# Optimization experiments

Hardware: AMD Instinct MI355X
Metric: run time of the kernel (lower is better)

## Reference

```python
"""Hybrid bidirectional encoder block (1 layer), parallel head groups (Hymba-style).

The mixing sub-layer has one pre-RMSNorm, one combined input projection and one output
projection. The mixing width D_INNER = D_MODEL is split into two head groups:
  * group A (512 ch): 4 bidirectional mLSTM heads (head dim 128), chunkwise-parallel,
    exponential input gate, sigmoid forget gate, running-max stabiliser; one forward and
    one backward scan with separate i/f gate columns, the two directions summed.
  * group B (512 ch): bidirectional Hyena order-2 operator. Implicit per-channel filters of
    length L = SEQ are produced by an FFN with sine activations over sinusoidal position
    features times an exponential-decay window. The forward and backward filters are
    separate outputs, joined into one two-sided kernel and applied by FFT with zero padding
    to 2L. The gates come from width-3 centred convolved projections.
Each group output is RMS-normalised per head / channel group, then the groups are
concatenated and passed through a single output projection. The channel mixer is a dense
squared-ReLU MLP. Both sub-layers use sandwich RMSNorm (pre and post); the post-norm output
is added to the residual.

Inputs : x (BATCH, SEQ, D_MODEL) float32 plus parameters (see setup_inputs).
Output : (BATCH, SEQ, D_MODEL).
"""
import math
import jax, jax.numpy as jnp
from jax import lax

D_MODEL = 1024
BATCH = 4
SEQ = 4096
DEPTH = 1

D_INNER = D_MODEL
M_WIDTH = D_INNER // 2
M_HEADS = 4
M_HEAD_DIM = M_WIDTH // M_HEADS
H_WIDTH = D_INNER - M_WIDTH
H_GROUPS = 8
HYENA_ORDER = 2
N_DIR = 2
CHUNK = 128
FILTER_EMB = 33
FILTER_HIDDEN = 64
N_SIN = 3
DECAY_TARGET = 1e-2
FAST_DECAY_PCT = 0.3
SLOW_DECAY_PCT = 1.5
D_FF = 4 * D_MODEL
N_GATE = 2 * N_DIR * M_HEADS
EPS = 1e-6

OFF_MQ = 0
OFF_MK = OFF_MQ + M_WIDTH
OFF_HV = OFF_MK + M_WIDTH
OFF_HX1 = OFF_HV + H_WIDTH
OFF_HX2 = OFF_HX1 + H_WIDTH
N_CONV = OFF_HX2 + H_WIDTH
OFF_MV = N_CONV
OFF_MO = OFF_MV + M_WIDTH
OFF_GATE = OFF_MO + M_WIDTH
N_IN = OFF_GATE + N_GATE


def rms_norm(x, w):
    xf = x.astype(jnp.float32)
    y = xf * lax.rsqrt(jnp.mean(xf * xf, axis=-1, keepdims=True) + EPS)
    return (y * w.astype(jnp.float32)).astype(x.dtype)


def short_conv3(u, w, b):
    up = jnp.pad(u, ((0, 0), (1, 1), (0, 0)))
    return up[:, :-2] * w[0] + up[:, 1:-1] * w[1] + up[:, 2:] * w[2] + b


def mlstm_chunkwise(q, k, v, log_i, log_f):
    """One-direction stabilised mLSTM. q,k,v (B,H,S,D) f32; log_i, log_f (B,H,S).
    Returns (B,H,S,D) = (C_t q_t) / max(|n_t . q_t|, 1)."""
    B, H, S, D = q.shape
    L = CHUNK
    NC = S // L
    qc = q.reshape(B, H, NC, L, D)
    kc = k.reshape(B, H, NC, L, D)
    vc = v.reshape(B, H, NC, L, D)
    li = log_i.reshape(B, H, NC, L)
    bcum = jnp.cumsum(log_f.reshape(B, H, NC, L), axis=-1)
    g = bcum[..., -1]
    a = g[..., None] - bcum + li

    def step(carry, xs):
        C, n, m = carry
        k_c, v_c, a_c, g_c = xs
        m_new = jnp.maximum(g_c + m, jnp.max(a_c, axis=-1))
        decay = jnp.exp(g_c + m - m_new)
        w = jnp.exp(a_c - m_new[..., None])
        C_new = decay[..., None, None] * C + jnp.einsum('bhl,bhld,bhle->bhde', w, k_c, v_c)
        n_new = decay[..., None] * n + jnp.einsum('bhl,bhld->bhd', w, k_c)
        return (C_new, n_new, m_new), (C, n, m)

    init = (jnp.zeros((B, H, D, D), jnp.float32),
            jnp.zeros((B, H, D), jnp.float32),
            jnp.zeros((B, H), jnp.float32))
    xs = (jnp.moveaxis(kc, 2, 0), jnp.moveaxis(vc, 2, 0),
          jnp.moveaxis(a, 2, 0), jnp.moveaxis(g, 2, 0))
    _, (C_s, n_s, m_s) = lax.scan(step, init, xs)
    C_s = jnp.moveaxis(C_s, 0, 2)
    n_s = jnp.moveaxis(n_s, 0, 2)
    m_s = jnp.moveaxis(m_s, 0, 2)

    causal = jnp.tril(jnp.ones((L, L), dtype=bool))
    dmat = bcum[..., :, None] - bcum[..., None, :] + li[..., None, :]
    dmat = jnp.where(causal, dmat, -jnp.inf)
    inter_log = bcum + m_s[..., None]
    m_t = jnp.maximum(inter_log, jnp.max(dmat, axis=-1))
    wts = jnp.exp(dmat - m_t[..., None])
    s_qk = jnp.einsum('bhctd,bhcsd->bhcts', qc, kc) * wts
    inter_scale = jnp.exp(inter_log - m_t)
    num = (jnp.einsum('bhcts,bhcse->bhcte', s_qk, vc)
           + inter_scale[..., None] * jnp.einsum('bhctd,bhcde->bhcte', qc, C_s))
    den = s_qk.sum(-1) + inter_scale * jnp.einsum('bhctd,bhcd->bhct', qc, n_s)
    h = num / jnp.maximum(jnp.abs(den), jnp.exp(-m_t))[..., None]
    return h.reshape(B, H, S, D)


def hyena_filters(L, w1, b1, w2, b2, w3, b3, w4, freq):
    """Implicit filters (L, N_DIR, HYENA_ORDER, H_WIDTH) from positions 0..L-1."""
    bands = (FILTER_EMB - 1) // 2
    t = jnp.linspace(0.0, 1.0, L, dtype=jnp.float32)[:, None]
    t_resc = jnp.arange(L, dtype=jnp.float32)[:, None]
    ang = 2.0 * math.pi * t_resc / L
    f = jnp.linspace(1e-4, bands - 1, bands, dtype=jnp.float32)[None, :]
    z = jnp.concatenate([t, jnp.cos(f * ang), -jnp.sin(f * ang)], axis=-1)
    fr = freq.astype(jnp.float32)
    h = jnp.sin(fr[0] * (z @ w1.astype(jnp.float32) + b1.astype(jnp.float32)))
    h = jnp.sin(fr[1] * (h @ w2.astype(jnp.float32) + b2.astype(jnp.float32)))
    h = jnp.sin(fr[2] * (h @ w3.astype(jnp.float32) + b3.astype(jnp.float32)))
    h = (h @ w4.astype(jnp.float32)).reshape(L, N_DIR, HYENA_ORDER, H_WIDTH)
    max_decay = math.log(DECAY_TARGET) / FAST_DECAY_PCT
    min_decay = math.log(DECAY_TARGET) / SLOW_DECAY_PCT
    deltas = jnp.linspace(min_decay, max_decay, H_WIDTH, dtype=jnp.float32)
    window = jnp.exp(-t[:, :, None, None] * jnp.abs(deltas))
    return h * window


def two_sided_fft_conv(u, k_fwd, k_bwd, bias):
    """y_t = sum_{s<=t} k_fwd[t-s] u_s + sum_{s>t} k_bwd[s-t] u_s + bias*u_t.
    u (B,S,C) f32; k_fwd,k_bwd (S,C)."""
    S = u.shape[1]
    kern = jnp.concatenate([k_fwd, jnp.zeros_like(k_fwd[:1]), k_bwd[:0:-1]], axis=0)
    K = jnp.fft.rfft(kern, axis=0)
    U = jnp.fft.rfft(u, n=2 * S, axis=1)
    y = jnp.fft.irfft(U * K[None], n=2 * S, axis=1)[:, :S]
    return y + u * bias


def group_rms(u, n_groups, w):
    B, S, C = u.shape
    ug = u.reshape(B, S, n_groups, C // n_groups)
    ug = ug * lax.rsqrt(jnp.mean(ug * ug, axis=-1, keepdims=True) + EPS)
    return ug.reshape(B, S, C) * w.astype(jnp.float32)


def setup_inputs(seed: int = 0) -> dict:
    key = jax.random.key(seed)
    ks = jax.random.split(key, 32)
    f32 = jnp.float32
    nrm = lambda k, shape, scale: jax.random.normal(k, shape, f32) * scale
    gain = lambda k, n: 1.0 + 0.05 * jax.random.normal(k, (n,), f32)
    i_bias = nrm(ks[6], (M_HEADS,), 0.1)
    f_bias = jnp.linspace(3.0, 6.0, M_HEADS, dtype=f32) + nrm(ks[7], (M_HEADS,), 0.1)
    i_bias_b = nrm(ks[8], (M_HEADS,), 0.1)
    f_bias_b = jnp.linspace(3.0, 6.0, M_HEADS, dtype=f32) + nrm(ks[9], (M_HEADS,), 0.1)
    return {
        "x": jax.random.normal(ks[0], (BATCH, SEQ, D_MODEL), f32),
        "norm_mix_pre": gain(ks[1], D_MODEL),
        "norm_mix_post": gain(ks[2], D_MODEL),
        "norm_mlp_pre": gain(ks[3], D_MODEL),
        "norm_mlp_post": gain(ks[4], D_MODEL),
        "w_in": nrm(ks[5], (D_MODEL, N_IN), D_MODEL ** -0.5),
        "b_gates": jnp.concatenate([i_bias, f_bias, i_bias_b, f_bias_b]),
        "conv_w": nrm(ks[10], (3, N_CONV), 3 ** -0.5),
        "conv_b": nrm(ks[11], (N_CONV,), 0.02),
        "mlstm_norm_w": gain(ks[12], M_WIDTH),
        "hyena_norm_w": gain(ks[13], H_WIDTH),
        "filt_w1": nrm(ks[14], (FILTER_EMB, FILTER_HIDDEN), FILTER_EMB ** -0.5),
        "filt_b1": nrm(ks[15], (FILTER_HIDDEN,), 0.02),
        "filt_w2": nrm(ks[16], (FILTER_HIDDEN, FILTER_HIDDEN), FILTER_HIDDEN ** -0.5),
        "filt_b2": nrm(ks[17], (FILTER_HIDDEN,), 0.02),
        "filt_w3": nrm(ks[18], (FILTER_HIDDEN, FILTER_HIDDEN), FILTER_HIDDEN ** -0.5),
        "filt_b3": nrm(ks[19], (FILTER_HIDDEN,), 0.02),
        "filt_w4": nrm(ks[20], (FILTER_HIDDEN, N_DIR * HYENA_ORDER * H_WIDTH), FILTER_HIDDEN ** -0.5),
        "filt_freq": 1.0 + 0.05 * jax.random.normal(ks[21], (N_SIN, FILTER_HIDDEN), f32),
        "filt_bias": nrm(ks[22], (HYENA_ORDER, H_WIDTH), 0.1),
        "w_out": nrm(ks[23], (D_INNER, D_MODEL), D_INNER ** -0.5),
        "w_mlp_in": nrm(ks[24], (D_MODEL, D_FF), D_MODEL ** -0.5),
        "w_mlp_out": nrm(ks[25], (D_FF, D_MODEL), D_FF ** -0.5),
    }


def reference(x, norm_mix_pre, norm_mix_post, norm_mlp_pre, norm_mlp_post, w_in, b_gates,
              conv_w, conv_b, mlstm_norm_w, hyena_norm_w, filt_w1, filt_b1, filt_w2, filt_b2,
              filt_w3, filt_b3, filt_w4, filt_freq, filt_bias, w_out, w_mlp_in, w_mlp_out):
    B, S, _ = x.shape
    f32 = jnp.float32
    for _layer in range(DEPTH):
        hn = rms_norm(x, norm_mix_pre)
        proj = (hn @ w_in).astype(f32)
        cv = short_conv3(proj[..., :N_CONV], conv_w.astype(f32), conv_b.astype(f32))

        def heads(u):
            return u.reshape(B, S, M_HEADS, M_HEAD_DIM).transpose(0, 2, 1, 3)
        q = heads(jax.nn.silu(cv[..., OFF_MQ:OFF_MQ + M_WIDTH]))
        k = heads(jax.nn.silu(cv[..., OFF_MK:OFF_MK + M_WIDTH])) * (M_HEAD_DIM ** -0.5)
        v = heads(proj[..., OFF_MV:OFF_MV + M_WIDTH])
        o_gate = jax.nn.sigmoid(proj[..., OFF_MO:OFF_MO + M_WIDTH])
        gates = (proj[..., OFF_GATE:OFF_GATE + N_GATE] + b_gates.astype(f32)).transpose(0, 2, 1)
        gates = gates.reshape(B, 2 * N_DIR, M_HEADS, S)
        h_fwd = mlstm_chunkwise(q, k, v, gates[:, 0], jax.nn.log_sigmoid(gates[:, 1]))
        flip = lambda u: jnp.flip(u, axis=2)
        h_bwd = flip(mlstm_chunkwise(flip(q), flip(k), flip(v), flip(gates[:, 2]),
                                     flip(jax.nn.log_sigmoid(gates[:, 3]))))
        h_m = (h_fwd + h_bwd).transpose(0, 2, 1, 3).reshape(B, S, M_WIDTH) * o_gate
        y_m = group_rms(h_m, M_HEADS, mlstm_norm_w)

        filt = hyena_filters(S, filt_w1, filt_b1, filt_w2, filt_b2, filt_w3, filt_b3,
                             filt_w4, filt_freq)
        fb = filt_bias.astype(f32)
        z = cv[..., OFF_HV:OFF_HV + H_WIDTH]
        z = cv[..., OFF_HX1:OFF_HX1 + H_WIDTH] * two_sided_fft_conv(z, filt[:, 0, 0], filt[:, 1, 0], fb[0])
        z = cv[..., OFF_HX2:OFF_HX2 + H_WIDTH] * two_sided_fft_conv(z, filt[:, 0, 1], filt[:, 1, 1], fb[1])
        y_h = group_rms(z, H_GROUPS, hyena_norm_w)

        mix = jnp.concatenate([y_m, y_h], axis=-1).astype(x.dtype) @ w_out
        x = x + rms_norm(mix, norm_mix_post)

        hm = rms_norm(x, norm_mlp_pre)
        ff = jnp.square(jax.nn.relu(hm @ w_mlp_in)) @ w_mlp_out
        x = x + rms_norm(ff, norm_mlp_post)
    return x
```

## Files before the change

### kernel.hip

```cpp
#if defined(__HIP_DEVICE_COMPILE__)
#pragma clang attribute push(__attribute__((target("no-packed-fp32-ops"))), apply_to = function)
#endif
#include <hip/hip_runtime.h>
#include <hip/hip_cooperative_groups.h>
#include <cstdio>
namespace cg = cooperative_groups;

#ifndef MULTI_LAUNCH
#define MULTI_LAUNCH 0
#endif

typedef unsigned short u16;
using bf16x8 = __attribute__((ext_vector_type(8))) short;
using f32x16 = __attribute__((ext_vector_type(16))) float;
#define DI __device__ __forceinline__
#define MFMA(a, b, c) __builtin_amdgcn_mfma_f32_32x32x16_bf16((a), (b), (c), 0, 0, 0)

constexpr int SEQ = 4096, DM = 1024, NTOK = 16384, NIN = 3600, NINP = 3712, DFF = 4096;
constexpr float EPS = 1e-6f;
constexpr size_t MiB = 1u << 20;
constexpr size_t OFF_WINT = 0, OFF_WOUTT = 8 * MiB, OFF_W1T = 10 * MiB, OFF_W2T = 18 * MiB;
constexpr size_t OFF_XN = 26 * MiB, OFF_QA = 26 * MiB, OFF_KA = 42 * MiB;
constexpr size_t OFF_FILT = 58 * MiB, OFF_QKPRE = 90 * MiB, OFF_A2 = 90 * MiB;
constexpr size_t OFF_HYT = 122 * MiB, OFF_VT = 170 * MiB, OFF_OG = 186 * MiB, OFF_GATES = 202 * MiB;
// ... 512 lines not shown
  r4_pass<1, true>(x, tid, 128, tw + 255, tw + 127);
  r4_pass<2, true>(x, tid, 512, tw + 1023, tw + 511);
  r4_pass<8, true>(x, tid, 2048, tw + 4095, tw + 2047);
  __syncthreads();
}

DI float hy_conv(const u16* __restrict__ pr, int t, float w0, float w1, float w2, float cb) {
  const float a = t > 0 ? bf2f(pr[t - 1]) : 0.f;
  const float b = bf2f(pr[t]);
  const float c = t < 4095 ? bf2f(pr[t + 1]) : 0.f;
  return w0 * a + w1 * b + w2 * c + cb;
}

DI void hy_conv4(const u16* __restrict__ pr, int t0, float w0, float w1, float w2, float cb, float (&o)[4]) {
  const ushort4 c = *(const ushort4*)(pr + t0);
  const float pm = t0 > 0 ? bf2f(pr[t0 - 1]) : 0.f;
  const float pn = t0 + 4 < 4096 ? bf2f(pr[t0 + 4]) : 0.f;
  const float x0 = bf2f(c.x), x1 = bf2f(c.y), x2 = bf2f(c.z), x3 = bf2f(c.w);
  o[0] = w0 * pm + w1 * x0 + w2 * x1 + cb;
  o[1] = w0 * x0 + w1 * x1 + w2 * x2 + cb;
  o[2] = w0 * x1 + w1 * x2 + w2 * x3 + cb;
  o[3] = w0 * x2 + w1 * x3 + w2 * pn + cb;
}

DI void hyena_unit(const Params& p, int ch, char* smem) {
  float2* buf = (float2*)smem;
  const int tid = opaque_tid();
  const u16* hyT = (const u16*)(p.ws + OFF_HYT);
  const float* filt = (const float*)(p.ws + OFF_FILT);
  float* z2T = (float*)(p.ws + OFF_Z2T);
  const float2* tw = (const float2*)(p.ws + OFF_TW);
  float2 Kr[32];
#pragma unroll 1
  for (int ord = 0; ord < 2; ++ord) {
    const float* kf = filt + (size_t)((0 * 2 + ord) * 512 + ch) * 4096;
    const float* kb = filt + (size_t)((1 * 2 + ord) * 512 + ch) * 4096;
    const float fb = p.filt_bias[ord * 512 + ch];
    __syncthreads();
#pragma unroll
    for (int g = 0; g < 4; ++g) {
      const int n0 = g * 1024 + tid * 4;
      float4 v = *(const float4*)(kf + n0);
      if (n0 == 0) v.x += fb;
      *(float4*)(buf + n0) = make_float4(v.x, 0.f, v.y, 0.f);
      *(float4*)(buf + n0 + 2) = make_float4(v.z, 0.f, v.w, 0.f);
      const float4 r = *(const float4*)(kb + 4092 - n0);
      const float e0 = (n0 == 0) ? 0.f : kb[4096 - n0];
      *(float4*)(buf + 4096 + n0) = make_float4(e0, 0.f, r.w, 0.f);
      *(float4*)(buf + 4096 + n0 + 2) = make_float4(r.z, 0.f, r.y, 0.f);
    }
    fft_fwd(buf, tid, tw);
#pragma unroll
    for (int j = 0; j < 32; ++j) {
      const float2 v = buf[tid + 256 * j];
      Kr[j] = make_float2(v.x * (1.f / 8192.f), v.y * (1.f / 8192.f));
    }
    const int gcol = 1024 + (1 + ord) * 512 + ch;
    const float gw0 = p.conv_w[gcol], gw1 = p.conv_w[2560 + gcol], gw2 = p.conv_w[5120 + gcol], gcb = p.conv_b[gcol];
    const int vcol = 1024 + ch;
    const float vw0 = p.conv_w[vcol], vw1 = p.conv_w[2560 + vcol], vw2 = p.conv_w[5120 + vcol], vcb = p.conv_b[vcol];
#pragma unroll 1
    for (int pr = 0; pr < 2; ++pr) {
      const int b0 = 2 * pr, b1 = 2 * pr + 1;
      __syncthreads();
      if (ord == 0) {
        const u16* u0 = hyT + ((size_t)((0 * 4 + b0) * 512 + ch)) * 4096;
        const u16* u1 = hyT + ((size_t)((0 * 4 + b1) * 512 + ch)) * 4096;
#pragma unroll
        for (int g = 0; g < 4; ++g) {
          const int t0 = g * 1024 + tid * 4;
          float a[4], b[4];
          hy_conv4(u0, t0, vw0, vw1, vw2, vcb, a);
          hy_conv4(u1, t0, vw0, vw1, vw2, vcb, b);
          *(float4*)(buf + t0) = make_float4(a[0], b[0], a[1], b[1]);
          *(float4*)(buf + t0 + 2) = make_float4(a[2], b[2], a[3], b[3]);
          *(float4*)(buf + 4096 + t0) = make_float4(0.f, 0.f, 0.f, 0.f);
          *(float4*)(buf + 4096 + t0 + 2) = make_float4(0.f, 0.f, 0.f, 0.f);
        }
      } else {
        const float* u0 = z2T + ((size_t)(b0 * 512 + ch)) * 4096;
        const float* u1 = z2T + ((size_t)(b1 * 512 + ch)) * 4096;
#pragma unroll
        for (int g = 0; g < 4; ++g) {
          const int t0 = g * 1024 + tid * 4;
          const float4 a = *(const float4*)(u0 + t0);
          const float4 b = *(const float4*)(u1 + t0);
          *(float4*)(buf + t0) = make_float4(a.x, b.x, a.y, b.y);
          *(float4*)(buf + t0 + 2) = make_float4(a.z, b.z, a.w, b.w);
          *(float4*)(buf + 4096 + t0) = make_float4(0.f, 0.f, 0.f, 0.f);
          *(float4*)(buf + 4096 + t0 + 2) = make_float4(0.f, 0.f, 0.f, 0.f);
        }
      }
      fft_fwd(buf, tid, tw);
#pragma unroll
      for (int j = 0; j < 32; ++j) {
        const float2 v = buf[tid + 256 * j];
        buf[tid + 256 * j] = make_float2(v.x * Kr[j].x - v.y * Kr[j].y, v.x * Kr[j].y + v.y * Kr[j].x);
      }
      fft_inv(buf, tid, tw);
      const u16* g0 = hyT + ((size_t)(((1 + ord) * 4 + b0) * 512 + ch)) * 4096;
      const u16* g1 = hyT + ((size_t)(((1 + ord) * 4 + b1) * 512 + ch)) * 4096;
      float* o0 = z2T + ((size_t)(b0 * 512 + ch)) * 4096;
      float* o1 = z2T + ((size_t)(b1 * 512 + ch)) * 4096;
#pragma unroll
      for (int g = 0; g < 4; ++g) {
        const int t0 = g * 1024 + tid * 4;
        const float4 y01 = *(const float4*)(buf + t0);
        const float4 y23 = *(const float4*)(buf + t0 + 2);
        float ga[4], gb[4];
        hy_conv4(g0, t0, gw0, gw1, gw2, gcb, ga);
        hy_conv4(g1, t0, gw0, gw1, gw2, gcb, gb);
        *(float4*)(o0 + t0) = make_float4(ga[0] * y01.x, ga[1] * y01.z, ga[2] * y23.x, ga[3] * y23.z);
        *(float4*)(o1 + t0) = make_float4(gb[0] * y01.y, gb[1] * y01.w, gb[2] * y23.y, gb[3] * y23.w);
      }
    }
  }
  __syncthreads();
}

DI void mlstm_local_unit(const Params& p, int u, char* smem) {
  float* s_gi = (float*)smem;
  float* s_lf = s_gi + 128;
  float* s_a = s_lf + 128;
  float* s_w = s_a + 128;
  const int tid = opaque_tid(), lane = tid & 63, wave = tid >> 6, lr = lane & 31, hh = lane >> 5;
  const int j = u & 31, dir = (u >> 5) & 1, bh = u >> 6, h = bh & 3, b = bh >> 2;
  const int T0 = b * 4096 + j * 128;
  const float* gates = (const float*)(p.ws + OFF_GATES);
  const u16* vT = (const u16*)(p.ws + OFF_VT);
  const u16* kaT = (const u16*)(p.ws + OFF_KAT);
  float* CL = p.out;
  float* nl = (float*)(p.ws + OFF_NL);
  float* mloc = (float*)(p.ws + OFF_MLOC);
  float* gsum = (float*)(p.ws + OFF_GSUM);
  __syncthreads();
  if (tid < 128) {
    const int T = T0 + tid;
    s_gi[tid] = gates[(size_t)T * 16 + dir * 8 + h] + p.b_gates[dir * 8 + h];
    s_lf[tid] = log_sigmoid(gates[(size_t)T * 16 + dir * 8 + 4 + h] + p.b_gates[dir * 8 + 4 + h]);
  }
  __syncthreads();
  float gtot = 0.f;
  if (tid < 128) {
    float pre = 0.f;
#pragma unroll 4
    for (int m = 0; m < 128; ++m) {
      const float v = s_lf[m];
      if (m < tid) pre += v;
      gtot += v;
    }
    s_a[tid] = (dir == 0) ? (gtot - pre - s_lf[tid] + s_gi[tid]) : (pre + s_gi[tid]);
  }
  __syncthreads();
  if (tid < 128) {
    float mx = -3.0e38f;
#pragma unroll 4
    for (int m = 0; m < 128; ++m) mx = fmaxf(mx, s_a[m]);
    s_w[tid] = expf(s_a[tid] - mx);
    if (tid == 0) { mloc[u] = mx; gsum[u] = gtot; }
  }
  __syncthreads();
  f32x16 acc[4];
#pragma unroll
  for (int d = 0; d < 4; ++d)
#pragma unroll
    for (int r = 0; r < 16; ++r) acc[d][r] = 0.f;
  const u16* vrow = vT + ((size_t)(bh * 128 + wave * 32 + lr)) * 4096 + j * 128 + hh * 8;
  const u16* kbase = kaT + ((size_t)(bh * 128 + lr)) * 4096 + j * 128 + hh * 8;
#pragma unroll 4
  for (int ks = 0; ks < 8; ++ks) {
    const bf16x8 av = *(const bf16x8*)(vrow + ks * 16);
    bf16x8 a;
#pragma unroll
    for (int i = 0; i < 8; ++i) a[i] = (short)f2bf(bf2f((u16)av[i]) * s_w[ks * 16 + hh * 8 + i]);
#pragma unroll
    for (int dt = 0; dt < 4; ++dt) {
      const bf16x8 bk = *(const bf16x8*)(kbase + (size_t)(dt * 32) * 4096 + ks * 16);
      acc[dt] = MFMA(a, bk, acc[dt]);
    }
  }
  float* dst = CL + (size_t)u * 16384;
#pragma unroll
  for (int dt = 0; dt < 4; ++dt)
#pragma unroll
    for (int r = 0; r < 16; ++r) dst[(wave * 32 + crow(r, hh)) * 128 + dt * 32 + lr] = acc[dt][r];
  if (tid < 128) {
    const u16* kr = kaT + ((size_t)(bh * 128 + tid)) * 4096 + j * 128;
    float s = 0.f;
#pragma unroll 2
    for (int l = 0; l < 128; l += 8) {
      const bf16x8 kv = *(const bf16x8*)(kr + l);
#pragma unroll
      for (int i = 0; i < 8; ++i) s += s_w[l + i] * bf2f((u16)kv[i]);
    }
    nl[(size_t)u * 128 + tid] = s;
  }
}

DI void scan_unit(const Params& p, int unit) {
  const int tid = opaque_tid();
  const int sc = unit >> 4, part = unit & 15, dir = sc & 1;
  float* CL = p.out;
  float* nl = (float*)(p.ws + OFF_NL);
  const float* mloc = (const float*)(p.ws + OFF_MLOC);
  const float* gsum = (const float*)(p.ws + OFF_GSUM);
  float* ms = (float*)(p.ws + OFF_MS);
  const int idx = part * 1024 + tid * 4;
  float4 C = make_float4(0.f, 0.f, 0.f, 0.f);
  float nst = 0.f, m = 0.f;
  const bool do_n = (part == 0) && (tid < 128);
  float4 pf[4];
#pragma unroll
  for (int q = 0; q < 4; ++q) {
    const int jj = dir ? 31 - q : q;
    pf[q] = *(const float4*)(CL + (size_t)(sc * 32 + jj) * 16384 + idx);
  }
#pragma unroll 1
  for (int c0 = 0; c0 < 32; c0 += 4) {
#pragma unroll
    for (int q = 0; q < 4; ++q) {
      const int c = c0 + q;
      const int jj = dir ? 31 - c : c;
      const int u = sc * 32 + jj;
      const float4 cl = pf[q];
      *(float4*)(CL + (size_t)u * 16384 + idx) = C;
      if (c + 4 < 32) {
        const int j2 = dir ? 31 - (c + 4) : (c + 4);
        pf[q] = *(const float4*)(CL + (size_t)(sc * 32 + j2) * 16384 + idx);
      }
      const float g = gsum[u], ml = mloc[u];
      const float mn = fmaxf(g + m, ml);
      const float dec = expf(g + m - mn), scl = expf(ml - mn);
      C.x = dec * C.x + scl * cl.x; C.y = dec * C.y + scl * cl.y; C.z = dec * C.z + scl * cl.z; C.w = dec * C.w + scl * cl.w;
      if (do_n) {
        const float nv = nl[(size_t)u * 128 + tid];
        nl[(size_t)u * 128 + tid] = nst;
        nst = dec * nst + scl * nv;
      }
      if (part == 0 && tid == 0) ms[u] = m;
      m = mn;
    }
  }
}

template <int DIR>
DI void mlstm_dir(const Params& p, int bh, int j, char* smem, f32x16 (&hs)[4]) {
  float* s_gi = (float*)smem;
  float* s_lf = s_gi + 128;
  float* s_bc = s_lf + 128;
  float* s_r = s_bc + 128;
  float* s_al = s_r + 128;
  float* s_fl = s_al + 128;
  float* s_is = s_fl + 128;
  const int tid = opaque_tid(), lane = tid & 63, wave = tid >> 6, lr = lane & 31, hh = lane >> 5;
  u16* Pl = (u16*)(smem + 4096) + wave * (32 * 136);
  const int h = bh & 3, b = bh >> 2;
  const int T0 = b * 4096 + j * 128;
  const float* gates = (const float*)(p.ws + OFF_GATES);
  const u16* qa = (const u16*)(p.ws + OFF_QA);
  const u16* ka = (const u16*)(p.ws + OFF_KA);
  const u16* vT = (const u16*)(p.ws + OFF_VT);
  const float* CS = p.out;
  const float* ns = (const float*)(p.ws + OFF_NL);
  const float* ms = (const float*)(p.ws + OFF_MS);
  u16* A2 = (u16*)(p.ws + OFF_A2);
  bf16x8 ones;
#pragma unroll
  for (int i = 0; i < 8; ++i) ones[i] = (short)0x3F80;
  const u16* qrow = qa + (size_t)(T0 + wave * 32 + lr) * 512 + h * 128 + hh * 8;
  const int u = (bh * 2 + DIR) * 32 + j;
  const float msu = ms[u];
  __syncthreads();
  if (tid < 128) {
    const int T = T0 + tid;
    s_gi[tid] = gates[(size_t)T * 16 + DIR * 8 + h] + p.b_gates[DIR * 8 + h];
    s_lf[tid] = log_sigmoid(gates[(size_t)T * 16 + DIR * 8 + 4 + h] + p.b_gates[DIR * 8 + 4 + h]);
  }
  __syncthreads();
  if (tid < 128) {
    float a = 0.f;
#pragma unroll 4
    for (int m = 0; m < 128; ++m) {
      const bool in = (DIR == 0) ? (m <= tid) : (m >= tid);
      a += in ? s_lf[m] : 0.f;
    }
    s_bc[tid] = a;
    s_r[tid] = s_gi[tid] - a;
  }
  __syncthreads();
  if (tid < 128) {
    float cm = -3.0e38f;
#pragma unroll 4
    for (int m = 0; m < 128; ++m) {
      const bool in = (DIR == 0) ? (m <= tid) : (m >= tid);
      cm = in ? fmaxf(cm, s_r[m]) : cm;
    }
    const float bc = s_bc[tid];
    const float mt = bc + fmaxf(msu, cm);
    s_al[tid] = bc - mt;
    s_fl[tid] = expf(-mt);
    s_is[tid] = expf(bc + msu - mt);
  }
  __syncthreads();
  {
    f32x16 S[4];
#pragma unroll
    for (int st = 0; st < 4; ++st)
#pragma unroll
      for (int r = 0; r < 16; ++r) S[st][r] = 0.f;
    const u16* kbase = ka + (size_t)(T0 + lr) * 512 + h * 128 + hh * 8;
#pragma unroll 4
    for (int ks = 0; ks < 8; ++ks) {
      const bf16x8 a = *(const bf16x8*)(qrow + ks * 16);
#pragma unroll
      for (int st = 0; st < 4; ++st) {
        const bf16x8 bk = *(const bf16x8*)(kbase + (size_t)(st * 32) * 512 + ks * 16);
        S[st] = MFMA(a, bk, S[st]);
      }
    }
#pragma unroll
    for (int st = 0; st < 4; ++st) {
      const int sl = st * 32 + lr;
      const float rs = s_r[sl];
#pragma unroll
      for (int r = 0; r < 16; ++r) {
        const int tl = wave * 32 + crow(r, hh);
        const bool valid = (DIR == 0) ? (sl <= tl) : (sl >= tl);
        const float pv = valid ? S[st][r] * __expf(s_al[tl] + rs) : 0.f;
        Pl[crow(r, hh) * 136 + sl] = f2bf(pv);
      }
    }
  }
  __syncthreads();
#pragma unroll
  for (int eh = 0; eh < 2; ++eh) {
    f32x16 N[3];
#pragma unroll
    for (int e = 0; e < 3; ++e)
#pragma unroll
      for (int r = 0; r < 16; ++r) N[e][r] = 0.f;
    {
      const u16* vbase = vT + ((size_t)(bh * 128 + eh * 64 + lr)) * 4096 + j * 128 + hh * 8;
#pragma unroll 4
      for (int ks = 0; ks < 8; ++ks) {
        const bf16x8 a = *(const bf16x8*)(Pl + lr * 136 + ks * 16 + hh * 8);
#pragma unroll
        for (int e2 = 0; e2 < 2; ++e2) {
          const bf16x8 bv = *(const bf16x8*)(vbase + (size_t)(e2 * 32) * 4096 + ks * 16);
          N[e2] = MFMA(a, bv, N[e2]);
        }
        N[2] = MFMA(a, ones, N[2]);
      }
    }
    {
      const float isc = s_is[wave * 32 + lr];
      const float* cbase = CS + (size_t)u * 16384 + (size_t)(eh * 64 + lr) * 128 + hh * 8;
      const float* nbase = ns + (size_t)u * 128 + hh * 8;
#pragma unroll 4
      for (int ks = 0; ks < 8; ++ks) {
        const bf16x8 aq = *(const bf16x8*)(qrow + ks * 16);
        const bf16x8 a = scale8(aq, isc);
#pragma unroll
        for (int e2 = 0; e2 < 2; ++e2) {
          const float4 c0 = *(const float4*)(cbase + (size_t)(e2 * 32) * 128 + ks * 16);
          const float4 c1 = *(const float4*)(cbase + (size_t)(e2 * 32) * 128 + ks * 16 + 4);
          const float cv[8] = {c0.x, c0.y, c0.z, c0.w, c1.x, c1.y, c1.z, c1.w};
          N[e2] = MFMA(a, pack8(cv), N[e2]);
        }
        const float4 n0 = *(const float4*)(nbase + ks * 16);
        const float4 n1 = *(const float4*)(nbase + ks * 16 + 4);
        const float nv[8] = {n0.x, n0.y, n0.z, n0.w, n1.x, n1.y, n1.z, n1.w};
        N[2] = MFMA(a, pack8(nv), N[2]);
      }
    }
    u16* park = (u16*)(p.ws + OFF_HYT) + ((size_t)(bh * 32 + j) * 256 + tid) * 64 + eh * 32;
    bf16x8 pk[4];
    if (DIR == 1) {
#pragma unroll
      for (int q = 0; q < 4; ++q) pk[q] = *(const bf16x8*)(park + q * 8);
    }
#pragma unroll
    for (int r = 0; r < 16; ++r) {
      const int tl = wave * 32 + crow(r, hh);
      const float den = fmaxf(fabsf(N[2][r]), s_fl[tl]);
      const float inv = 1.f / den;
#pragma unroll
      for (int e2 = 0; e2 < 2; ++e2) {
        const float hv = N[e2][r] * inv;
        const int v = e2 * 16 + r;
        if (DIR == 0) pk[v >> 3][v & 7] = (short)f2bf(hv);
        else hs[eh * 2 + e2][r] = hv + bf2f((u16)pk[v >> 3][v & 7]);
      }
    }
    if (DIR == 0) {
#pragma unroll
      for (int q = 0; q < 4; ++q) *(bf16x8*)(park + q * 8) = pk[q];
    }
  }
}

DI void mlstm_out_unit(const Params& p, int unit, char* smem) {
  const int tid = opaque_tid(), lane = tid & 63, wave = tid >> 6, lr = lane & 31, hh = lane >> 5;
  const int j = unit & 31, bh = unit >> 5, h = bh & 3, b = bh >> 2;
  const int T0 = b * 4096 + j * 128;
  const u16* og = (const u16*)(p.ws + OFF_OG);
  u16* A2 = (u16*)(p.ws + OFF_A2);
  f32x16 hs[4];
  mlstm_dir<0>(p, bh, j, smem, hs);
  mlstm_dir<1>(p, bh, j, smem, hs);
  __syncthreads();
  float* wl = (float*)(smem + wave * 16384);
#pragma unroll
  for (int et = 0; et < 4; ++et)
#pragma unroll
    for (int r = 0; r < 16; ++r) wl[crow(r, hh) * 128 + et * 32 + lr] = hs[et][r];
  wave_lds_sync();
  {
    const int row = lane >> 1, half = lane & 1;
    const size_t T = (size_t)(T0 + wave * 32 + row);
    const u16* ogp = og + T * 512 + h * 128 + half * 64;
    const float* src = wl + row * 128 + half * 64;
    float g[64];
    float ss = 0.f;
#pragma unroll
    for (int q = 0; q < 8; ++q) {
      const bf16x8 o8 = *(const bf16x8*)(ogp + q * 8);
      const float4 h0 = *(const float4*)(src + q * 8), h1 = *(const float4*)(src + q * 8 + 4);
      g[q * 8 + 0] = h0.x * bf2f((u16)o8[0]); g[q * 8 + 1] = h0.y * bf2f((u16)o8[1]); g[q * 8 + 2] = h0.z * bf2f((u16)o8[2]); g[q * 8 + 3] = h0.w * bf2f((u16)o8[3]);
      g[q * 8 + 4] = h1.x * bf2f((u16)o8[4]); g[q * 8 + 5] = h1.y * bf2f((u16)o8[5]); g[q * 8 + 6] = h1.z * bf2f((u16)o8[6]); g[q * 8 + 7] = h1.w * bf2f((u16)o8[7]);
#pragma unroll
      for (int i = 0; i < 8; ++i) ss += g[q * 8 + i] * g[q * 8 + i];
    }
    ss += __shfl_xor(ss, 1, 64);
    const float rs = rsqrtf(ss * (1.f / 128.f) + EPS);
    const float* mw = p.mlstm_norm_w + h * 128 + half * 64;
    u16* dst = A2 + T * 1024 + h * 128 + half * 64;
#pragma unroll
    for (int q = 0; q < 8; ++q) {
      const float4 w0 = *(const float4*)(mw + q * 8), w1 = *(const float4*)(mw + q * 8 + 4);
      float o[8];
      o[0] = g[q * 8 + 0] * rs * w0.x; o[1] = g[q * 8 + 1] * rs * w0.y; o[2] = g[q * 8 + 2] * rs * w0.z; o[3] = g[q * 8 + 3] * rs * w0.w;
      o[4] = g[q * 8 + 4] * rs * w1.x; o[5] = g[q * 8 + 5] * rs * w1.y; o[6] = g[q * 8 + 6] * rs * w1.z; o[7] = g[q * 8 + 7] * rs * w1.w;
      *(bf16x8*)(dst + q * 8) = pack8(o);
    }
  }
}

DI void hyena_norm_unit(const Params& p, int unit, char* smem) {
  float* tile = (float*)smem;
  const int tid = opaque_tid();
  const int tt = unit & 63, g = (unit >> 6) & 7, b = unit >> 9;
  const float* z2T = (const float*)(p.ws + OFF_Z2T);
  u16* A2 = (u16*)(p.ws + OFF_A2);
  __syncthreads();
#pragma unroll 4
  for (int i = 0; i < 16; ++i) {
    const int cl = (tid >> 6) + 4 * i, tl = tid & 63;
    tile[cl * 65 + tl] = z2T[((size_t)(b * 512 + g * 64 + cl)) * 4096 + tt * 64 + tl];
  }
  __syncthreads();
  const int tl = tid >> 2, qd = tid & 3;
  float v[16];
  float ss = 0.f;
#pragma unroll
  for (int i = 0; i < 16; ++i) {
    v[i] = tile[(qd * 16 + i) * 65 + tl];
    ss += v[i] * v[i];
  }
  ss += __shfl_xor(ss, 1, 64);
  ss += __shfl_xor(ss, 2, 64);
  const float rs = rsqrtf(ss * (1.f / 64.f) + EPS);
  const size_t T = (size_t)b * 4096 + tt * 64 + tl;
  u16* dst = A2 + T * 1024 + 512 + g * 64 + qd * 16;
  const float* w = p.hyena_norm_w + g * 64 + qd * 16;
  float o[16];
#pragma unroll
  for (int i = 0; i < 16; ++i) o[i] = v[i] * rs * w[i];
  *(bf16x8*)(dst) = pack8(o);
  *(bf16x8*)(dst + 8) = pack8(o + 8);
}

template <int EPI>
DI void gemm_phase(const u16* A, const u16* Bt, int K, int ntn, void* outp, char* smem) {
  const int tid = threadIdx.x, lane = tid & 63, wave = tid >> 6, wr = wave >> 1, wc = wave & 1, lr = lane & 31, hh = lane >> 5;
  const int ntiles = tile_count(ntn);
  for (int id = blockIdx.x; id < ntiles; id += gridDim.x) {
    int mt, nt;
    tile_map(id, ntn, mt, nt);
    if (nt >= ntn) continue;
    const int m0 = mt * 256, n0 = nt * 128;
    f32x16 acc[4][2];
    gemm_core<false>(A, Bt, K, m0, n0, smem, acc);
    if (EPI == 0) {
#pragma unroll
      for (int i = 0; i < 4; ++i)
#pragma unroll
        for (int j = 0; j < 2; ++j)
#pragma unroll
          for (int r = 0; r < 16; ++r) {
            const int row = m0 + wr * 128 + i * 32 + crow(r, hh);
            const int col = n0 + wc * 64 + j * 32 + lr;
            ((float*)outp)[(size_t)row * 1024 + col] = acc[i][j][r];
          }
    } else {
      char* wl = smem + wave * 16384;
      stage_tile_ns<2>(acc, wl, lr, hh);
      wave_lds_sync();
      flush_tile_ns(wl, (u16*)outp + (size_t)(m0 + wr * 128) * 4096 + n0 + wc * 64, 4096, lane);
    }
  }
}

DI void phase_post_mix(const Params& p) {
  const int tid = threadIdx.x, lane = tid & 63, wave = tid >> 6;
  const float* mix = p.out;
  float* x1 = (float*)(p.ws + OFF_X1);
  u16* hm = (u16*)(p.ws + OFF_HM);
  for (int u = blockIdx.x; u < 1024; u += gridDim.x) {
#pragma unroll 2
    for (int rr = 0; rr < 4; ++rr) {
      const size_t row = (size_t)u * 16 + wave * 4 + rr;
      float4 mv[4], xv[4];
      float ss = 0.f;
#pragma unroll
      for (int i = 0; i < 4; ++i) {
        mv[i] = ((const float4*)(mix + row * DM))[lane + 64 * i];
        xv[i] = ((const float4*)(p.x + row * DM))[lane + 64 * i];
        ss += mv[i].x * mv[i].x + mv[i].y * mv[i].y + mv[i].z * mv[i].z + mv[i].w * mv[i].w;
      }
      ss = wave_sum(ss);
      const float rs = rsqrtf(ss * (1.f / DM) + EPS);
      float s2 = 0.f;
#pragma unroll
      for (int i = 0; i < 4; ++i) {
        const float4 w = ((const float4*)p.norm_mix_post)[lane + 64 * i];
        xv[i].x += mv[i].x * rs * w.x; xv[i].y += mv[i].y * rs * w.y; xv[i].z += mv[i].z * rs * w.z; xv[i].w += mv[i].w * rs * w.w;
        s2 += xv[i].x * xv[i].x + xv[i].y * xv[i].y + xv[i].z * xv[i].z + xv[i].w * xv[i].w;
        ((float4*)(x1 + row * DM))[lane + 64 * i] = xv[i];
      }
      s2 = wave_sum(s2);
      const float r2 = rsqrtf(s2 * (1.f / DM) + EPS);
#pragma unroll
      for (int i = 0; i < 4; ++i) {
        const float4 w = ((const float4*)p.norm_mlp_pre)[lane + 64 * i];
        ushort4 o;
        o.x = f2bf(xv[i].x * r2 * w.x); o.y = f2bf(xv[i].y * r2 * w.y); o.z = f2bf(xv[i].z * r2 * w.z); o.w = f2bf(xv[i].w * r2 * w.w);
        *(ushort4*)(hm + row * DM + (lane + 64 * i) * 4) = o;
      }
    }
  }
}

DI void phase_final(const Params& p) {
  const int tid = threadIdx.x, lane = tid & 63, wave = tid >> 6;
  const float* x1 = (const float*)(p.ws + OFF_X1);
  for (int u = blockIdx.x; u < 1024; u += gridDim.x) {
#pragma unroll 2
    for (int rr = 0; rr < 4; ++rr) {
      const size_t row = (size_t)u * 16 + wave * 4 + rr;
      float4 fv[4];
      float ss = 0.f;
#pragma unroll
      for (int i = 0; i < 4; ++i) {
        fv[i] = ((const float4*)(p.out + row * DM))[lane + 64 * i];
        ss += fv[i].x * fv[i].x + fv[i].y * fv[i].y + fv[i].z * fv[i].z + fv[i].w * fv[i].w;
      }
      ss = wave_sum(ss);
      const float rs = rsqrtf(ss * (1.f / DM) + EPS);
#pragma unroll
      for (int i = 0; i < 4; ++i) {
        const float4 w = ((const float4*)p.norm_mlp_post)[lane + 64 * i];
        const float4 xv = ((const float4*)(x1 + row * DM))[lane + 64 * i];
        float4 o;
        o.x = xv.x + fv[i].x * rs * w.x; o.y = xv.y + fv[i].y * rs * w.y; o.z = xv.z + fv[i].z * rs * w.z; o.w = xv.w + fv[i].w * rs * w.w;
        ((float4*)(p.out + row * DM))[lane + 64 * i] = o;
      }
    }
  }
}

DI void run_phase(const Params& p, int ph, char* smem) {
  switch (ph) {
    case 0: phase0(p, smem); break;
    case 1: phase1(p, smem); break;
    case 2: phase_qk(p, smem); break;
    case 3:
#ifdef DBL_HYONLY
      for (int u = blockIdx.x; u < 512; u += gridDim.x) hyena_unit(p, u, smem);
#endif
#ifdef DBL_MLONLY
      for (int u = blockIdx.x; u < 1024; u += gridDim.x) mlstm_local_unit(p, u, smem);
#endif
      for (int u = blockIdx.x; u < 512 + 1024; u += gridDim.x) {
        if (u < 512) hyena_unit(p, u, smem);
        else mlstm_local_unit(p, u - 512, smem);
      }
      break;
    case 4:
      for (int u = blockIdx.x; u < 512; u += gridDim.x) scan_unit(p, u);
      break;
    case 5:
      for (int u = blockIdx.x; u < 512 + 2048; u += gridDim.x) {
#ifndef DBG_SKIP_MLSTM
        if (u < 512) mlstm_out_unit(p, u, smem);
#else
        if (u < 512) { u16* A2 = (u16*)(p.ws + OFF_A2); const int T0 = (u >> 5 >> 2) * 4096 + (u & 31) * 128, hq = (u >> 5) & 3;
          for (int i = threadIdx.x; i < 128 * 128; i += 256) A2[(size_t)(T0 + (i >> 7)) * 1024 + hq * 128 + (i & 127)] = 0; }
#endif
#ifndef DBG_SKIP_HYENA
        else hyena_norm_unit(p, u - 512, smem);
#else
        else { const int un = u - 512; const int tt = un & 63, g = (un >> 6) & 7, b = un >> 9; u16* A2 = (u16*)(p.ws + OFF_A2);
          for (int i = threadIdx.x; i < 64 * 64; i += 256) A2[((size_t)b * 4096 + tt * 64 + (i >> 6)) * 1024 + 512 + g * 64 + (i & 63)] = 0x3F80; }
#endif
      }
      break;
    case 6: gemm_phase<0>((const u16*)(p.ws + OFF_A2), (const u16*)(p.ws + OFF_WOUTT), 1024, 8, p.out, smem); break;
    case 7: phase_post_mix(p); break;
    case 8: gemm_phase<1>((const u16*)(p.ws + OFF_HM), (const u16*)(p.ws + OFF_W1T), 1024, 32, p.ws + OFF_H, smem); break;
    case 9: gemm_phase<0>((const u16*)(p.ws + OFF_H), (const u16*)(p.ws + OFF_W2T), 4096, 8, p.out, smem); break;
    case 10: phase_final(p); break;
  }
}
constexpr int NPHASE = 11;

#define XB_XCNT(j)  (256  + 64 * (j))
#define XB_XSUB(j)  (1280 + 64 * (j))
#define XB_XGEN(j)  (2304 + 64 * (j))
#define XB_TOP      3328
#define XB_TOPGEN   3392
#define XCD_BAR_WORDS 3456
DI unsigned xb_ld(unsigned* p) { return __hip_atomic_load(p, __ATOMIC_RELAXED, __HIP_MEMORY_SCOPE_AGENT); }
DI unsigned xb_add(unsigned* p, unsigned v) { return __hip_atomic_fetch_add(p, v, __ATOMIC_RELAXED, __HIP_MEMORY_SCOPE_AGENT); }
DI unsigned xb_xcc_id() { return (unsigned)__builtin_amdgcn_s_getreg((3 << 11) | 20) & 0xFu; }
struct XcdBar { unsigned* bar; unsigned x, nloc, nx; };
DI void xcd_barrier(XcdBar& b) {
  asm volatile("s_waitcnt vmcnt(0)" ::: "memory");
  __syncthreads();
  if (threadIdx.x == 0) {
    unsigned* bar = b.bar;
    __builtin_amdgcn_s_waitcnt(0);
    if (b.nloc == 0u) {
      const unsigned G = gridDim.x;
      unsigned sum, cnt, mine;
      for (;;) {
        sum = 0u; cnt = 0u; mine = 0u;
#pragma unroll
        for (unsigned j = 0; j < 16; ++j) { const unsigned c = xb_ld(&bar[XB_XCNT(j)]); sum += c; cnt += (c > 0u) ? 1u : 0u; mine = (j == b.x) ? c : mine; }
        if (sum == G) break;
        __builtin_amdgcn_s_sleep(1);
      }
      b.nloc = mine > 0u ? mine : 1u; b.nx = cnt > 0u ? cnt : 1u;
    }
    const unsigned nloc = b.nloc, nx = b.nx;
    const unsigned old = xb_add(&bar[XB_XSUB(b.x)], 1u);
    const unsigned gen = old / nloc;
    if (old + 1u == (gen + 1u) * nloc) {
      __builtin_amdgcn_fence(__ATOMIC_RELEASE, "agent");
      asm volatile("s_waitcnt vmcnt(0)" ::: "memory");
      const unsigned og = xb_add(&bar[XB_TOP], 1u);
      const unsigned tg = og / nx;
      if (og + 1u == (tg + 1u) * nx) xb_add(&bar[XB_TOPGEN], 1u);
      else while (xb_ld(&bar[XB_TOPGEN]) == tg) __builtin_amdgcn_s_sleep(1);
      __builtin_amdgcn_fence(__ATOMIC_ACQUIRE, "agent");
      xb_add(&bar[XB_XGEN(b.x)], 1u);
      asm volatile("s_waitcnt vmcnt(0)" ::: "memory");
    } else {
      while (xb_ld(&bar[XB_XGEN(b.x)]) == gen) __builtin_amdgcn_s_sleep(1);
      __builtin_amdgcn_fence(__ATOMIC_ACQUIRE, "agent");
      asm volatile("s_waitcnt vmcnt(0)" ::: "memory");
    }
  }
  __syncthreads();
}

#if MULTI_LAUNCH
template <int PH>
// ... 108 lines not shown
```

Measured before the change: 1.304 ms.

## Stage K, V and C tiles through XOR-swizzled LDS in mLSTM intra-chunk kernel

The mLSTM chunk kernel now loads the K tile, the V^T tile and the fp32 C-state tile (converted to bf16 once) into shared memory with coalesced 16-byte loads and an XOR swizzle. MFMA operands are then read from LDS instead of from strided global loads issued per wave. This removes redundant global traffic, since several waves previously re-read the same rows, and avoids repeated per-wave fp32-to-bf16 packing. The cost is extra __syncthreads barriers, LDS reuse of one region for V and C, and more LDS pressure that could lower occupancy.

```diff
diff --git a/kernel.hip b/kernel.hip
--- a/kernel.hip
+++ b/kernel.hip
@@ -838,22 +838,42 @@
     s_is[tid] = expf(bc + msu - mt);
   }
   __syncthreads();
+  char* Kt = smem + 4096;
+  char* R2 = smem + 40960;
+  {
+#pragma unroll
+    for (int bt = 0; bt < 2; ++bt) {
+      uint4 kq[4];
+#pragma unroll
+      for (int i = 0; i < 4; ++i) {
+        const int q = tid + 256 * (bt * 4 + i), row = q >> 4, ch = q & 15;
+        kq[i] = *(const uint4*)(ka + (size_t)(T0 + row) * 512 + h * 128 + ch * 8);
+      }
+#pragma unroll
+      for (int i = 0; i < 4; ++i) {
+        const int q = tid + 256 * (bt * 4 + i), row = q >> 4, ch = q & 15;
+        *(uint4*)(Kt + row * 256 + ((ch ^ (row & 15)) << 4)) = kq[i];
+      }
+    }
+  }
+  __syncthreads();
   {
     f32x16 S[4];
 #pragma unroll
     for (int st = 0; st < 4; ++st)
 #pragma unroll
       for (int r = 0; r < 16; ++r) S[st][r] = 0.f;
-    const u16* kbase = ka + (size_t)(T0 + lr) * 512 + h * 128 + hh * 8;
 #pragma unroll 4
     for (int ks = 0; ks < 8; ++ks) {
       const bf16x8 a = *(const bf16x8*)(qrow + ks * 16);
 #pragma unroll
       for (int st = 0; st < 4; ++st) {
-        const bf16x8 bk = *(const bf16x8*)(kbase + (size_t)(st * 32) * 512 + ks * 16);
+        const int krow = st * 32 + lr;
+        const bf16x8 bk = *(const bf16x8*)(Kt + krow * 256 + (((ks * 2 + hh) ^ (krow & 15)) << 4));
         S[st] = MFMA(a, bk, S[st]);
       }
     }
+    __syncthreads();
 #pragma unroll
     for (int st = 0; st < 4; ++st) {
       const int sl = st * 32 + lr;
@@ -867,7 +887,6 @@
       }
     }
   }
-  __syncthreads();
 #pragma unroll
   for (int eh = 0; eh < 2; ++eh) {
     f32x16 N[3];
@@ -876,21 +895,52 @@
 #pragma unroll
       for (int r = 0; r < 16; ++r) N[e][r] = 0.f;
     {
-      const u16* vbase = vT + ((size_t)(bh * 128 + eh * 64 + lr)) * 4096 + j * 128 + hh * 8;
+      uint4 vq[4];
+#pragma unroll
+      for (int i = 0; i < 4; ++i) {
+        const int q = tid + 256 * i, row = q >> 4, ch = q & 15;
+        vq[i] = *(const uint4*)(vT + ((size_t)(bh * 128 + eh * 64 + row)) * 4096 + j * 128 + ch * 8);
+      }
+#pragma unroll
+      for (int i = 0; i < 4; ++i) {
+        const int q = tid + 256 * i, row = q >> 4, ch = q & 15;
+        *(uint4*)(R2 + row * 256 + ((ch ^ (row & 15)) << 4)) = vq[i];
+      }
+    }
+    __syncthreads();
+    {
 #pragma unroll 4
       for (int ks = 0; ks < 8; ++ks) {
         const bf16x8 a = *(const bf16x8*)(Pl + lr * 136 + ks * 16 + hh * 8);
 #pragma unroll
         for (int e2 = 0; e2 < 2; ++e2) {
-          const bf16x8 bv = *(const bf16x8*)(vbase + (size_t)(e2 * 32) * 4096 + ks * 16);
+          const int vrow = e2 * 32 + lr;
+          const bf16x8 bv = *(const bf16x8*)(R2 + vrow * 256 + (((ks * 2 + hh) ^ (vrow & 15)) << 4));
           N[e2] = MFMA(a, bv, N[e2]);
         }
         N[2] = MFMA(a, ones, N[2]);
       }
     }
     {
+      bf16x8 cq[4];
+#pragma unroll
+      for (int i = 0; i < 4; ++i) {
+        const int q = tid + 256 * i, row = q >> 4, ch = q & 15;
+        const float* src = CS + (size_t)u * 16384 + (size_t)(eh * 64 + row) * 128 + ch * 8;
+        const float4 c0 = *(const float4*)(src), c1 = *(const float4*)(src + 4);
+        const float cv[8] = {c0.x, c0.y, c0.z, c0.w, c1.x, c1.y, c1.z, c1.w};
+        cq[i] = pack8(cv);
+      }
+      __syncthreads();
+#pragma unroll
+      for (int i = 0; i < 4; ++i) {
+        const int q = tid + 256 * i, row = q >> 4, ch = q & 15;
+        *(bf16x8*)(R2 + row * 256 + ((ch ^ (row & 15)) << 4)) = cq[i];
+      }
+    }
+    __syncthreads();
+    {
       const float isc = s_is[wave * 32 + lr];
-      const float* cbase = CS + (size_t)u * 16384 + (size_t)(eh * 64 + lr) * 128 + hh * 8;
       const float* nbase = ns + (size_t)u * 128 + hh * 8;
 #pragma unroll 4
       for (int ks = 0; ks < 8; ++ks) {
@@ -898,10 +948,9 @@
         const bf16x8 a = scale8(aq, isc);
 #pragma unroll
         for (int e2 = 0; e2 < 2; ++e2) {
-          const float4 c0 = *(const float4*)(cbase + (size_t)(e2 * 32) * 128 + ks * 16);
-          const float4 c1 = *(const float4*)(cbase + (size_t)(e2 * 32) * 128 + ks * 16 + 4);
-          const float cv[8] = {c0.x, c0.y, c0.z, c0.w, c1.x, c1.y, c1.z, c1.w};
-          N[e2] = MFMA(a, pack8(cv), N[e2]);
+          const int crw = e2 * 32 + lr;
+          const bf16x8 bc = *(const bf16x8*)(R2 + crw * 256 + (((ks * 2 + hh) ^ (crw & 15)) << 4));
+          N[e2] = MFMA(a, bc, N[e2]);
         }
         const float4 n0 = *(const float4*)(nbase + ks * 16);
         const float4 n1 = *(const float4*)(nbase + ks * 16 + 4);
@@ -909,6 +958,7 @@
         N[2] = MFMA(a, pack8(nv), N[2]);
       }
     }
+    __syncthreads();
     u16* park = (u16*)(p.ws + OFF_HYT) + ((size_t)(bh * 32 + j) * 256 + tid) * 64 + eh * 32;
     bf16x8 pk[4];
     if (DIR == 1) {
```

New measurement: 1.260 ms. -3.4%, faster.
